# Performance work log

Measured on AMD Instinct MI355X. Metric: run time of the kernel, lower is better.

The kernel has to match this reference:

```python
"""Hybrid decoder layer: parallel forgetting-attention (FoX) and sliding-window GQA with attention sinks + ALiBi,
merged by per-channel sigmoid gates (Griffin-style), Mamba-style SiLU gate per branch, adaLN conditioning,
DeepNorm post-normalisation.

Inputs:  x (BATCH, SEQ, D_MODEL) float32, c (BATCH, D_MODEL) float32, per-layer parameters with leading DEPTH axis.
Output:  (BATCH, SEQ, D_MODEL).
"""
import jax, jax.numpy as jnp
from jax import lax
import numpy as np

D_MODEL = 2048
BATCH = 1
SEQ = 8192
DEPTH = 1

FOX_HEADS = 8
FOX_HEAD_DIM = 128
FOX_WIDTH = FOX_HEADS * FOX_HEAD_DIM
SWA_Q_HEADS = 16
SWA_KV_HEADS = 4
SWA_HEAD_DIM = 64
SWA_GROUP = SWA_Q_HEADS // SWA_KV_HEADS
SWA_WIDTH = SWA_Q_HEADS * SWA_HEAD_DIM
SWA_KV_WIDTH = SWA_KV_HEADS * SWA_HEAD_DIM
WINDOW = 128
Q_BLOCK = 128
LN_EPS = 1e-5
NEG_INF = -1e30
DEEPNORM_ALPHA = (2.0 * DEPTH) ** 0.25
DEEPNORM_BETA = (8.0 * DEPTH) ** -0.25

_SPLIT_SIZES = (FOX_WIDTH, FOX_WIDTH, FOX_WIDTH, FOX_HEADS,
                SWA_WIDTH, SWA_KV_WIDTH, SWA_KV_WIDTH,
                FOX_WIDTH, SWA_WIDTH,
                D_MODEL, D_MODEL)
IN_WIDTH = sum(_SPLIT_SIZES)
SPLIT_IDX = tuple(int(v) for v in np.cumsum(_SPLIT_SIZES)[:-1])


def _layer_norm(x):
    xf = x.astype(jnp.float32)
    mu = jnp.mean(xf, axis=-1, keepdims=True)
    var = jnp.mean(jnp.square(xf - mu), axis=-1, keepdims=True)
    return ((xf - mu) * lax.rsqrt(var + LN_EPS)).astype(x.dtype)


def _forgetting_attention(q, k, v, fgate_logit, b_f):
    B, S, H, Dh = q.shape
    log_f = jax.nn.log_sigmoid(fgate_logit.astype(jnp.float32) + b_f.astype(jnp.float32))
    cum = jnp.cumsum(log_f, axis=1)
    cum_k = cum.transpose(0, 2, 1)[:, :, None, :]
    nb = S // Q_BLOCK
    qb = q.reshape(B, nb, Q_BLOCK, H, Dh).transpose(1, 0, 2, 3, 4)
    cqb = cum.reshape(B, nb, Q_BLOCK, H).transpose(1, 0, 2, 3)
    qpos = jnp.arange(S, dtype=jnp.int32).reshape(nb, Q_BLOCK)
    kpos = jnp.arange(S, dtype=jnp.int32)
    scale = Dh ** -0.5

    def block(args):
        qi, ci, pi = args
        s = jnp.einsum('bqhd,bkhd->bhqk', qi, k).astype(jnp.float32) * scale
        s = s + ci.transpose(0, 2, 1)[..., None] - cum_k
        mask = kpos[None, :] <= pi[:, None]
        s = jnp.where(mask[None, None], s, NEG_INF)
        p = jax.nn.softmax(s, axis=-1).astype(v.dtype)
        return jnp.einsum('bhqk,bkhd->bqhd', p, v)

    out = lax.map(block, (qb, cqb, qpos))
    return out.transpose(1, 0, 2, 3, 4).reshape(B, S, H * Dh)


def _sliding_window_attention(q, k, v, sinks):
    B, S, HQ, d = q.shape
    nb = S // WINDOW
    qb = q.reshape(B, nb, WINDOW, SWA_KV_HEADS, SWA_GROUP, d)
    kb = k.reshape(B, nb, WINDOW, SWA_KV_HEADS, d)
    vb = v.reshape(B, nb, WINDOW, SWA_KV_HEADS, d)
    pad = ((0, 0), (1, 0), (0, 0), (0, 0), (0, 0))
    kk = jnp.concatenate([jnp.pad(kb, pad)[:, :-1], kb], axis=2)
    vv = jnp.concatenate([jnp.pad(vb, pad)[:, :-1], vb], axis=2)
    s = jnp.einsum('bnqhgd,bnkhd->bnhgqk', qb, kk).astype(jnp.float32) * (d ** -0.5)
    i = jnp.arange(WINDOW, dtype=jnp.int32)[:, None]
    j = jnp.arange(2 * WINDOW, dtype=jnp.int32)[None, :]
    dist = (i - j + WINDOW)
    n = jnp.arange(nb, dtype=jnp.int32)[:, None, None]
    kpos_abs = n * WINDOW - WINDOW + j[None]
    valid = (dist[None] >= 0) & (dist[None] < WINDOW) & (kpos_abs >= 0)
    slopes = 2.0 ** (-8.0 * (jnp.arange(HQ, dtype=jnp.float32) + 1.0) / HQ)
    slopes = slopes.reshape(SWA_KV_HEADS, SWA_GROUP)
    s = s - slopes[:, :, None, None] * dist.astype(jnp.float32)
    s = jnp.where(valid[None, :, None, None], s, NEG_INF)
    sink = jnp.broadcast_to(sinks.astype(jnp.float32).reshape(SWA_KV_HEADS, SWA_GROUP)[:, :, None, None],
                            s.shape[:-1] + (1,))
    p = jax.nn.softmax(jnp.concatenate([s, sink], axis=-1), axis=-1)[..., :-1].astype(v.dtype)
    out = jnp.einsum('bnhgqk,bnkhd->bnqhgd', p, vv)
    return out.reshape(B, S, HQ * d)


def setup_inputs(seed: int = 0) -> dict:
    key = jax.random.key(seed)
    ks = jax.random.split(key, 13)
    f32 = jnp.float32
    nrm = lambda k, shape, s: jax.random.normal(k, shape, f32) * s
    x = nrm(ks[0], (BATCH, SEQ, D_MODEL), 1.0)
    c = nrm(ks[1], (BATCH, D_MODEL), 1.0)
    w_ada = nrm(ks[2], (DEPTH, D_MODEL, 3 * D_MODEL), 0.5 * D_MODEL ** -0.5)
    b_ada = nrm(ks[3], (DEPTH, 3 * D_MODEL), 0.02)
    w_in = nrm(ks[4], (DEPTH, D_MODEL, IN_WIDTH), D_MODEL ** -0.5)
    b_f = jnp.linspace(2.0, 7.0, FOX_HEADS, dtype=f32)[None, :] + nrm(ks[5], (DEPTH, FOX_HEADS), 0.1)
    attn_sinks = nrm(ks[6], (DEPTH, SWA_Q_HEADS), 1.0)
    w_br_fox = nrm(ks[7], (DEPTH, FOX_WIDTH, D_MODEL), DEEPNORM_BETA * FOX_WIDTH ** -0.5)
    w_br_swa = nrm(ks[8], (DEPTH, SWA_WIDTH, D_MODEL), DEEPNORM_BETA * SWA_WIDTH ** -0.5)
    w_out = nrm(ks[9], (DEPTH, D_MODEL, D_MODEL), DEEPNORM_BETA * D_MODEL ** -0.5)
    ln_g = 1.0 + nrm(ks[10], (DEPTH, D_MODEL), 0.02)
    ln_b = nrm(ks[11], (DEPTH, D_MODEL), 0.02)
    return {"x": x, "c": c, "w_ada": w_ada, "b_ada": b_ada, "w_in": w_in, "b_f": b_f,
            "attn_sinks": attn_sinks, "w_br_fox": w_br_fox, "w_br_swa": w_br_swa,
            "w_out": w_out, "ln_g": ln_g, "ln_b": ln_b}


def reference(x, c, w_ada, b_ada, w_in, b_f, attn_sinks, w_br_fox, w_br_swa, w_out, ln_g, ln_b):
    B, S, D = x.shape
    for l in range(DEPTH):
        ada = c @ w_ada[l] + b_ada[l]
        shift, scale, gate = jnp.split(ada, 3, axis=-1)
        h = _layer_norm(x) * (1.0 + scale[:, None, :]) + shift[:, None, :]
        proj = h @ w_in[l]
        (fq, fk, fv, flog, sq, sk, sv, g_fox, g_swa, m_fox, m_swa) = jnp.split(proj, SPLIT_IDX, axis=-1)
        o_fox = _forgetting_attention(fq.reshape(B, S, FOX_HEADS, FOX_HEAD_DIM),
                                      fk.reshape(B, S, FOX_HEADS, FOX_HEAD_DIM),
                                      fv.reshape(B, S, FOX_HEADS, FOX_HEAD_DIM),
                                      flog, b_f[l])
        o_swa = _sliding_window_attention(sq.reshape(B, S, SWA_Q_HEADS, SWA_HEAD_DIM),
                                          sk.reshape(B, S, SWA_KV_HEADS, SWA_HEAD_DIM),
                                          sv.reshape(B, S, SWA_KV_HEADS, SWA_HEAD_DIM),
                                          attn_sinks[l])
        y_fox = (o_fox * jax.nn.silu(g_fox)) @ w_br_fox[l]
        y_swa = (o_swa * jax.nn.silu(g_swa)) @ w_br_swa[l]
        merged = jax.nn.sigmoid(m_fox) * y_fox + jax.nn.sigmoid(m_swa) * y_swa
        sub = merged @ w_out[l]
        z = DEEPNORM_ALPHA * x + gate[:, None, :] * sub
        x = _layer_norm(z) * ln_g[l] + ln_b[l]
    return x
```

## Files before the change

kernel.hip:

```cpp
#include <hip/hip_runtime.h>
#include <hip/hip_cooperative_groups.h>
#include <cstdio>
#include <cstdint>
#include <cmath>
namespace cg = cooperative_groups;
namespace pg8 {
#define PG8_LAS __attribute__((address_space(3)))
typedef unsigned short bf16_t;
typedef short bf16x8 __attribute__((ext_vector_type(8)));
typedef float f32x4 __attribute__((ext_vector_type(4)));
typedef unsigned u32x4 __attribute__((ext_vector_type(4)));
constexpr int BM = 256, BK = 64, HALF = 128, HTB = HALF * BK * 2  , STAGE_BYTES = 8 * HTB, NXCD = 8, WGM = 8;

__host__ __device__ __forceinline__ int lds_byte(int r, int c) { const int st = (r >> 4) * 2 + (c >> 5), rr = r & 15, cc = c & 31, ob = rr * 64 + cc * 2; return st * 1024 + (ob ^ (((ob >> 9) & 1) << 5)); }
__host__ __device__ __forceinline__ void stage_rc(int b, int& R, int& C) { const int st = b / 1024, sb = b % 1024, swz = sb ^ (((sb >> 9) & 1) << 5); R = (st >> 1) * 16 + swz / 64; C = (st & 1) * 32 + (swz % 64) / 2; }
__host__ __device__ __forceinline__ int perm32(int rho) { const int n = rho >> 4, i = rho & 15; return 8 * (i >> 2) + 4 * n + (i & 3); }

struct Unit { int pm, pn; };
struct Gemm { const bf16_t* A; const bf16_t* Bt; int M, N, K; };

struct StaticOrder {
    int nM, nN, nwg, G, c;
    __host__ __device__ void init(int M, int N, int G_, int c_) { nM = M / BM; nN = N / BM; nwg = nM * nN; G = G_; c = c_; }
    __host__ __device__ bool next(int i, Unit& u) const {
// ... 2 lines not shown
        const int nig = WGM * nN, gid = wgid / nig, fm = gid * WGM, gsz = (nM - fm) < WGM ? (nM - fm) : WGM;
        u.pm = fm + ((wgid % nig) % gsz); u.pn = (wgid % nig) / gsz; return true;
    }
    __device__ __forceinline__ void a_ready(const Unit&) const {}
    __device__ __forceinline__ void done(const Unit&) const {}
};

__device__ __forceinline__ unsigned cvt_pk_bf16(float lo, float hi) { unsigned r; asm volatile("v_cvt_pk_bf16_f32 %0, %1, %2" : "=v"(r) : "v"(lo), "v"(hi)); return r; }
typedef float f32x2 __attribute__((ext_vector_type(2)));

typedef unsigned u32x4e __attribute__((ext_vector_type(4)));
__device__ __forceinline__ float bf_lo(unsigned w) { return __builtin_bit_cast(float, w << 16); }
__device__ __forceinline__ float bf_hi(unsigned w) { return __builtin_bit_cast(float, w & 0xffff0000u); }
__device__ __forceinline__ float sigmoidf_fast(float x) { return __builtin_amdgcn_rcpf(1.0f + __builtin_amdgcn_exp2f(-1.4426950408889634f * x)); }
constexpr int LDP = 10752;
constexpr int C_FQ = 0, C_FK = 1024, C_FV = 2048, C_SQ = 3072, C_SK = 4096, C_SV = 4352, C_GF = 4608, C_GS = 5632, C_MF = 6656, C_MS = 8704;
constexpr float QS_FOX = 0.08838834764831845f * 1.4426950408889634f;
constexpr float QS_SWA = 0.125f * 1.4426950408889634f;

struct EpiProj {
    static constexpr bool PERM = true, AFTER_DRAIN = false;
    bf16_t* O;
    __device__ __forceinline__ void operator()(const f32x4 (&acc)[2][2][4][2], const Unit& u, int wr, int wc, int fr, int fq) const {
        const int pn = u.pn;
        int mode = 0; float sc = 1.f;
        if (pn < 4) sc = QS_FOX; else if (pn >= 12 && pn < 16) sc = QS_SWA; else if (pn >= 18 && pn < 26) mode = 1; else if (pn >= 26) mode = 2;
        const int row0 = u.pm * BM + wr * 64 + fr; const int col0 = pn * BM + wc * 32 + 8 * fq;
#pragma unroll
        for (int ai = 0; ai < 2; ++ai)
#pragma unroll
            for (int m = 0; m < 4; ++m) { bf16_t* rowp = O + (size_t)(row0 + ai * HALF + m * 16) * LDP + col0;
#pragma unroll
                for (int bj = 0; bj < 2; ++bj) { f32x4 v0 = acc[ai][bj][m][0], v1 = acc[ai][bj][m][1];
                    if (mode == 0) { v0 = v0 * sc; v1 = v1 * sc; }
                    else {
#pragma unroll
                        for (int e = 0; e < 4; ++e) { const float s0 = sigmoidf_fast(v0[e]), s1 = sigmoidf_fast(v1[e]); v0[e] = (mode == 1) ? v0[e] * s0 : s0; v1[e] = (mode == 1) ? v1[e] * s1 : s1; }
                    }
                    u32x4e w; w.x = cvt_pk_bf16(v0[0], v0[1]); w.y = cvt_pk_bf16(v0[2], v0[3]); w.z = cvt_pk_bf16(v1[0], v1[1]); w.w = cvt_pk_bf16(v1[2], v1[3]);
                    *(u32x4e*)(rowp + bj * HALF) = w; } }
    }
};
struct EpiPartial {
    static constexpr bool PERM = true, AFTER_DRAIN = false;
    float* part; const bf16_t* sig;
    __device__ __forceinline__ void operator()(const f32x4 (&acc)[2][2][4][2], const Unit& u, int wr, int wc, int fr, int fq) const {
        const int row0 = u.pm * BM + wr * 64 + fr; const int col0 = u.pn * BM + wc * 32 + 8 * fq;
#pragma unroll
        for (int ai = 0; ai < 2; ++ai)
#pragma unroll
            for (int m = 0; m < 4; ++m) { const size_t r = (size_t)(row0 + ai * HALF + m * 16);
#pragma unroll
                for (int bj = 0; bj < 2; ++bj) { const int c = col0 + bj * HALF;
                    const u32x4e s = *(const u32x4e*)(sig + r * LDP + c);
                    f32x4 v0 = acc[ai][bj][m][0], v1 = acc[ai][bj][m][1];
                    v0[0] *= bf_lo(s.x); v0[1] *= bf_hi(s.x); v0[2] *= bf_lo(s.y); v0[3] *= bf_hi(s.y);
                    v1[0] *= bf_lo(s.z); v1[1] *= bf_hi(s.z); v1[2] *= bf_lo(s.w); v1[3] *= bf_hi(s.w);
                    float* p = part + r * 2048 + c; *(f32x4*)p = v0; *(f32x4*)(p + 4) = v1; }
                asm volatile("" ::: "memory"); }
    }
};
struct EpiMerge {
    static constexpr bool PERM = true, AFTER_DRAIN = false;
    const float* part; const bf16_t* sig; bf16_t* O;
    __device__ __forceinline__ void operator()(const f32x4 (&acc)[2][2][4][2], const Unit& u, int wr, int wc, int fr, int fq) const {
        const int row0 = u.pm * BM + wr * 64 + fr; const int col0 = u.pn * BM + wc * 32 + 8 * fq;
#pragma unroll
        for (int ai = 0; ai < 2; ++ai)
#pragma unroll
            for (int m = 0; m < 4; ++m) { const size_t r = (size_t)(row0 + ai * HALF + m * 16);
#pragma unroll
                for (int bj = 0; bj < 2; ++bj) { const int c = col0 + bj * HALF;
                    const u32x4e s = *(const u32x4e*)(sig + r * LDP + c);
                    const float* p = part + r * 2048 + c; const f32x4 p0 = *(const f32x4*)p, p1 = *(const f32x4*)(p + 4);
                    f32x4 v0 = acc[ai][bj][m][0], v1 = acc[ai][bj][m][1];
                    v0[0] = p0[0] + v0[0] * bf_lo(s.x); v0[1] = p0[1] + v0[1] * bf_hi(s.x); v0[2] = p0[2] + v0[2] * bf_lo(s.y); v0[3] = p0[3] + v0[3] * bf_hi(s.y);
                    v1[0] = p1[0] + v1[0] * bf_lo(s.z); v1[1] = p1[1] + v1[1] * bf_hi(s.z); v1[2] = p1[2] + v1[2] * bf_lo(s.w); v1[3] = p1[3] + v1[3] * bf_hi(s.w);
                    u32x4e w; w.x = cvt_pk_bf16(v0[0], v0[1]); w.y = cvt_pk_bf16(v0[2], v0[3]); w.z = cvt_pk_bf16(v1[0], v1[1]); w.w = cvt_pk_bf16(v1[2], v1[3]);
                    *(u32x4e*)(O + r * 2048 + c) = w; }
                asm volatile("" ::: "memory"); }
    }
};
struct EpiZ {
    static constexpr bool PERM = true, AFTER_DRAIN = false;
    const float* x; const float* gate; float* z; float alpha;
    __device__ __forceinline__ void operator()(const f32x4 (&acc)[2][2][4][2], const Unit& u, int wr, int wc, int fr, int fq) const {
        const int row0 = u.pm * BM + wr * 64 + fr; const int col0 = u.pn * BM + wc * 32 + 8 * fq;
#pragma unroll
// ... 287 lines not shown
}

template <bool FOX>
__device__ __forceinline__ void naive_attn(const Args& a, LAS unsigned char* lds) {
    constexpr int D = FOX ? 128 : 64, NH = FOX ? 8 : 16;
    const int tid = threadIdx.x, lane = tid & 63, wave = tid >> 6, G = gridDim.x;
    const bf16* P = (const bf16*)(a.ws + WS_PROJ);
    const float* cum = (const float*)(a.ws + WS_CUM);
    const float* sinks = a.in[6];
    bf16* O = (bf16*)(a.ws + (FOX ? WS_AF : WS_AS));
    LAS float* qs = (LAS float*)(lds + wave * 1024);
    LAS float* ps = qs + 128;
    const int gw = blockIdx.x * NWAVES + wave, NGW = G * NWAVES;
    for (int row = gw; row < SEQ * NH; row += NGW) {
        const int t = row / NH, h = row % NH;
        const int cq = (FOX ? pg8::C_FQ : pg8::C_SQ) + h * D;
        const int ck = FOX ? (pg8::C_FK + h * D) : (pg8::C_SK + (h >> 2) * D);
        const int cv = FOX ? (pg8::C_FV + h * D) : (pg8::C_SV + (h >> 2) * D);
        const int cg = (FOX ? pg8::C_GF : pg8::C_GS) + h * D;
        if (FOX) { qs[2 * lane] = bf2f(P[(size_t)t * LDP + cq + 2 * lane]); qs[2 * lane + 1] = bf2f(P[(size_t)t * LDP + cq + 2 * lane + 1]); }
        else qs[lane] = bf2f(P[(size_t)t * LDP + cq + lane]);
        LDS_WAIT();
        const float Ft = FOX ? cum[h * SEQ + t] : 0.f;
        const float slope2 = FOX ? 0.f : exp2f(-8.0f * (float)(h + 1) / 16.0f) * LOG2E;
        const int lo = FOX ? 0 : (t - 127 > 0 ? t - 127 : 0);
        float mrun = NEG_BIG, l = 0.f, o0 = 0.f, o1 = 0.f;
        for (int s0 = lo; s0 <= t; s0 += 64) {
            const int s = s0 + lane; const bool valid = s <= t;
            float xv = NEG_BIG;
            if (valid) { const bf16* kr = P + (size_t)s * LDP + ck; float dot = 0.f;
                for (int d = 0; d < D; d += 8) { const v4u kk = *(const v4u*)(kr + d);
                    dot += qs[d] * pg8::bf_lo(kk.x) + qs[d + 1] * pg8::bf_hi(kk.x) + qs[d + 2] * pg8::bf_lo(kk.y) + qs[d + 3] * pg8::bf_hi(kk.y)
                         + qs[d + 4] * pg8::bf_lo(kk.z) + qs[d + 5] * pg8::bf_hi(kk.z) + qs[d + 6] * pg8::bf_lo(kk.w) + qs[d + 7] * pg8::bf_hi(kk.w); }
                xv = FOX ? dot + (Ft - cum[h * SEQ + s]) * LOG2E : dot - slope2 * (float)(t - s); }
            const float mx = wave_max(xv), mnew = fmaxf(mrun, mx), alpha = exp2f(mrun - mnew);
            const float p = valid ? exp2f(xv - mnew) : 0.f;
            l = l * alpha + wave_sum(p); o0 *= alpha; o1 *= alpha; mrun = mnew;
            ps[lane] = p; LDS_WAIT();
            const int nj = (t - s0 + 1) < 64 ? (t - s0 + 1) : 64;
            for (int j = 0; j < nj; ++j) { const float pj = ps[j]; const bf16* vr = P + (size_t)(s0 + j) * LDP + cv;
                if (FOX) { const unsigned vv = *(const unsigned*)(vr + 2 * lane); o0 += pj * pg8::bf_lo(vv); o1 += pj * pg8::bf_hi(vv); }
                else o0 += pj * bf2f(vr[lane]); }
            LDS_WAIT();
        }
        if (!FOX) l += exp2f(sinks[h] * LOG2E - mrun);
        const float inv = 1.f / l;
        if (FOX) { const unsigned gg = *(const unsigned*)(P + (size_t)t * LDP + cg + 2 * lane);
            *(unsigned*)(O + (size_t)t * 1024 + h * D + 2 * lane) = pk2(o0 * inv * pg8::bf_lo(gg), o1 * inv * pg8::bf_hi(gg)); }
        else O[(size_t)t * 1024 + h * D + lane] = (bf16)f2bf(o0 * inv * bf2f(P[(size_t)t * LDP + cg + lane]));
    }
}

__device__ __forceinline__ void phase_ln_out(const Args& a) {
    const int tid = threadIdx.x, lane = tid & 63, wave = tid >> 6, G = gridDim.x;
    const float* lng = a.in[10]; const float* lnb = a.in[11];
    const int gw = blockIdx.x * NWAVES + wave, NGW = G * NWAVES;
    for (int m = gw; m < SEQ; m += NGW) {
        f32x4* zr = (f32x4*)(a.out + (size_t)m * DM) + lane;
        f32x4 v[8]; float s = 0.f;
#pragma unroll
        for (int j = 0; j < 8; ++j) { v[j] = zr[64 * j]; s += (v[j].x + v[j].y) + (v[j].z + v[j].w); }
        const float mean = wave_sum(s) * (1.f / DM); float s2 = 0.f;
#pragma unroll
        for (int j = 0; j < 8; ++j) { v[j] = v[j] - mean; s2 += (v[j].x * v[j].x + v[j].y * v[j].y) + (v[j].z * v[j].z + v[j].w * v[j].w); }
// ... 73 lines not shown


typedef short s16x4 __attribute__((ext_vector_type(4)));
typedef short v4i16_t __attribute__((ext_vector_type(4)));
typedef float f32x2_t __attribute__((ext_vector_type(2)));
typedef __bf16 bf16x2_t __attribute__((ext_vector_type(2)));
#define MFMA32(a, b, c) __builtin_amdgcn_mfma_f32_32x32x16_bf16((a), (b), (c), 0, 0, 0)
__device__ __forceinline__ s16x4 vtr(LAS const unsigned char* p) { return __builtin_bit_cast(s16x4, __builtin_amdgcn_ds_read_tr16_b64_v4i16((LAS v4i16_t*)p)); }
__device__ __forceinline__ unsigned cvtpk(float lo, float hi) { f32x2_t v = {lo, hi}; bf16x2_t b = __builtin_convertvector(v, bf16x2_t); return __builtin_bit_cast(unsigned, b); }
__device__ __forceinline__ float xor32_max(float v) { auto rr = __builtin_amdgcn_permlane32_swap(__float_as_uint(v), __float_as_uint(v), false, false); return fmaxf(__uint_as_float(rr[0]), __uint_as_float(rr[1])); }
__device__ __forceinline__ float xor32_sum(float v) { auto rr = __builtin_amdgcn_permlane32_swap(__float_as_uint(v), __float_as_uint(v), false, false); return __uint_as_float(rr[0]) + __uint_as_float(rr[1]); }
__device__ __forceinline__ int crow(int i, int h) { return (i & 3) + 8 * (i >> 2) + 4 * h; }

template <bool FOX> struct AC {
    static constexpr int D = FOX ? 128 : 64, NDS = D / 16, NDB = D / 32;
    static constexpr int KSTR = D * 2 + 16, VSTR = FOX ? 320 : 192;
    static constexpr int OFF_K = 0, OFF_V = 128 * KSTR, OFF_B = OFF_V + 128 * VSTR, END = OFF_B + 512;
    static constexpr int CPR = D / 8, NCH = 128 * CPR / NTHREADS;
    static constexpr int W = FOX ? (1 << 30) : 128;
};

template <bool FOX>
__device__ __forceinline__ bool attn_tileA(LAS const unsigned char* Kb, LAS const float* Bb,
                                           const bf16x8 (&qf)[AC<FOX>::NDS], f32x16 (&oT)[AC<FOX>::NDB], float& m, float& l, bf16x8 (&pf)[2][2],
                                           int ka, int ta, int lane, float slope2) {
    typedef AC<FOX> C;
    const int dmax = ta + 31 - ka, dmin = ta - ka - 63;
    if (dmax < 0 || dmin >= C::W) return false;
    const bool need_mask = (dmin < 0) || (dmax >= C::W);
    const int r = lane & 31, h = lane >> 5;
    f32x16 s0, s1;
    if (FOX) {
#pragma unroll
        for (int g4 = 0; g4 < 4; ++g4) { const f32x4 b0 = *(LAS const f32x4*)(Bb + 8 * g4 + 4 * h), b1 = *(LAS const f32x4*)(Bb + 32 + 8 * g4 + 4 * h);
#pragma unroll
            for (int e = 0; e < 4; ++e) { s0[4 * g4 + e] = b0[e]; s1[4 * g4 + e] = b1[e]; } }
    } else {
#pragma unroll
        for (int i = 0; i < 16; ++i) { s0[i] = 0.f; s1[i] = 0.f; }
    }
    LAS const unsigned char* kp = Kb + r * C::KSTR + h * 16;
#pragma unroll
    for (int ds = 0; ds < C::NDS; ++ds) {
        const bf16x8 k0 = *(LAS const bf16x8*)(kp + ds * 32), k1 = *(LAS const bf16x8*)(kp + 32 * C::KSTR + ds * 32);
        s0 = MFMA32(k0, qf[ds], s0); s1 = MFMA32(k1, qf[ds], s1);
    }
    const int tl = ta + r - ka;
    if (!FOX) {
#pragma unroll
        for (int i = 0; i < 16; ++i) { const float d0 = (float)(tl - crow(i, h)); s0[i] -= slope2 * d0; s1[i] -= slope2 * (d0 - 32.f); }
    }
    if (need_mask) {
#pragma unroll
        for (int i = 0; i < 16; ++i) { const int d0 = tl - crow(i, h), d1 = d0 - 32;
            if (d0 < 0 || d0 >= C::W) s0[i] = -1e30f;
            if (d1 < 0 || d1 >= C::W) s1[i] = -1e30f; }
    }
    float mx = fmaxf(s0[0], s1[0]);
#pragma unroll
// ... 9 lines not shown
    for (int db = 0; db < C::NDB; ++db) oT[db] = oT[db] * alpha;
#pragma unroll
    for (int s = 0; s < 2; ++s) {
        v4u a, b;
        a.x = cvtpk(s0[8 * s], s0[8 * s + 1]); a.y = cvtpk(s0[8 * s + 2], s0[8 * s + 3]); a.z = cvtpk(s0[8 * s + 4], s0[8 * s + 5]); a.w = cvtpk(s0[8 * s + 6], s0[8 * s + 7]);
        b.x = cvtpk(s1[8 * s], s1[8 * s + 1]); b.y = cvtpk(s1[8 * s + 2], s1[8 * s + 3]); b.z = cvtpk(s1[8 * s + 4], s1[8 * s + 5]); b.w = cvtpk(s1[8 * s + 6], s1[8 * s + 7]);
        pf[0][s] = __builtin_bit_cast(bf16x8, a); pf[1][s] = __builtin_bit_cast(bf16x8, b);
    }
    return true;
}
template <bool FOX>
__device__ __forceinline__ void attn_tileB(LAS const unsigned char* Vb, f32x16 (&oT)[AC<FOX>::NDB], const bf16x8 (&pf)[2][2], int lane) {
    typedef AC<FOX> C;
    const int h = lane >> 5;
    const int i16 = lane & 15, qq = i16 >> 2, pp = i16 & 3, blk = (lane >> 4) & 1;
    LAS const unsigned char* vp = Vb + (4 * h + qq) * C::VSTR + (16 * blk + 4 * pp) * 2;
#pragma unroll
    for (int db = 0; db < C::NDB; ++db)
#pragma unroll
        for (int b = 0; b < 2; ++b)
#pragma unroll
            for (int s = 0; s < 2; ++s) {
                const s16x4 lo = vtr(vp + (32 * b + 16 * s) * C::VSTR + 64 * db), hi = vtr(vp + (32 * b + 16 * s + 8) * C::VSTR + 64 * db);
                const bf16x8 va = __builtin_shufflevector(lo, hi, 0, 1, 2, 3, 4, 5, 6, 7);
                oT[db] = MFMA32(va, pf[b][s], oT[db]);
            }
}

template <bool FOX>
__device__ __forceinline__ void stage_load(v4u (&kr)[AC<FOX>::NCH], v4u (&vr)[AC<FOX>::NCH], const bf16* Pk, const bf16* Pv, int key0, int tid) {
    typedef AC<FOX> C;
#pragma unroll
    for (int i = 0; i < C::NCH; ++i) { const int c = tid + NTHREADS * i, row = c / C::CPR, ch = c % C::CPR; const size_t off = (size_t)(key0 + row) * LDP + ch * 8;
        kr[i] = *(const v4u*)(Pk + off); vr[i] = *(const v4u*)(Pv + off); }
}
template <bool FOX>
__device__ __forceinline__ void stage_store(const v4u (&kr)[AC<FOX>::NCH], const v4u (&vr)[AC<FOX>::NCH], LAS unsigned char* lds, int tid) {
    typedef AC<FOX> C;
#pragma unroll
    for (int i = 0; i < C::NCH; ++i) { const int c = tid + NTHREADS * i, row = c / C::CPR, ch = c % C::CPR;
        *(LAS v4u*)(lds + C::OFF_K + row * C::KSTR + ch * 16) = kr[i]; *(LAS v4u*)(lds + C::OFF_V + row * C::VSTR + ch * 16) = vr[i]; }
}

__device__ __forceinline__ void fox_unit(const Args& a, LAS unsigned char* lds, int hd, int qb) {
    typedef AC<true> C;
    const int tid = threadIdx.x, lane = tid & 63, wave = __builtin_amdgcn_readfirstlane(tid >> 6), rg = wave & 3, g = wave >> 2;
    const int r = lane & 31, hh = lane >> 5;
    const bf16* P = (const bf16*)(a.ws + WS_PROJ);
    const bf16* Pq = P + pg8::C_FQ + hd * 128; const bf16* Pk = P + pg8::C_FK + hd * 128; const bf16* Pv = P + pg8::C_FV + hd * 128; const bf16* Pg = P + pg8::C_GF + hd * 128;
    const float* cumh = (const float*)(a.ws + WS_CUM) + (size_t)hd * SEQ;
    bf16* O = (bf16*)(a.ws + WS_AF);
    const int q0 = 128 * qb, tq = q0 + 32 * rg + r;
    bf16x8 qf[C::NDS];
#pragma unroll
    for (int ds = 0; ds < C::NDS; ++ds) qf[ds] = *(const bf16x8*)(Pq + (size_t)tq * LDP + ds * 16 + hh * 8);
    const float Fq0 = cumh[q0];
    f32x16 oT[C::NDB];
#pragma unroll
    for (int db = 0; db < C::NDB; ++db)
#pragma unroll
        for (int i = 0; i < 16; ++i) oT[db][i] = 0.f;
    float m = -1e20f, l = 0.f;
    v4u kr[C::NCH], vr[C::NCH]; float breg = 0.f;
    stage_load<true>(kr, vr, Pk, Pv, 0, tid); if (tid < 128) breg = cumh[tid];
    LAS float* ldsB = (LAS float*)(lds + C::OFF_B);
    for (int s = 0; s <= qb; ++s) {
        __syncthreads();
        stage_store<true>(kr, vr, lds, tid); if (tid < 128) ldsB[tid] = (Fq0 - breg) * LOG2E;
        __syncthreads();
        bf16x8 pf[2][2];
        const bool act = attn_tileA<true>(lds + C::OFF_K + 64 * g * C::KSTR, ldsB + 64 * g, qf, oT, m, l, pf, 128 * s + 64 * g, q0 + 32 * rg, lane, 0.f);
        if (s < qb) { stage_load<true>(kr, vr, Pk, Pv, 128 * (s + 1), tid); if (tid < 128) breg = cumh[128 * (s + 1) + tid]; }
        if (act) attn_tileB<true>(lds + C::OFF_V + 64 * g * C::VSTR, oT, pf, lane);
    }
    __syncthreads();
    LAS float* mg = (LAS float*)lds + rg * (66 * 64) + lane;
    if (g == 1) {
#pragma unroll
        for (int db = 0; db < C::NDB; ++db)
#pragma unroll
            for (int i = 0; i < 16; ++i) mg[(db * 16 + i) * 64] = oT[db][i];
        mg[64 * 64] = m; mg[65 * 64] = l;
    }
    __syncthreads();
    if (g == 0) {
        const float m1 = mg[64 * 64], l1 = mg[65 * 64], mt = fmaxf(m, m1), a0 = __builtin_amdgcn_exp2f(m - mt), a1 = __builtin_amdgcn_exp2f(m1 - mt);
        const float inv = 1.0f / xor32_sum(a0 * l + a1 * l1);
        const float s0 = a0 * inv, s1 = a1 * inv;
#pragma unroll
        for (int db = 0; db < C::NDB; ++db)
#pragma unroll
            for (int g4 = 0; g4 < 4; ++g4) { const int d = 32 * db + 8 * g4 + 4 * hh;
                asm volatile("" ::: "memory");
                const v2u gg = *(const v2u*)(Pg + (size_t)tq * LDP + d);
                const float o0 = (s0 * oT[db][4 * g4] + s1 * mg[(db * 16 + 4 * g4) * 64]) * pg8::bf_lo(gg.x), o1 = (s0 * oT[db][4 * g4 + 1] + s1 * mg[(db * 16 + 4 * g4 + 1) * 64]) * pg8::bf_hi(gg.x);
                const float o2 = (s0 * oT[db][4 * g4 + 2] + s1 * mg[(db * 16 + 4 * g4 + 2) * 64]) * pg8::bf_lo(gg.y), o3 = (s0 * oT[db][4 * g4 + 3] + s1 * mg[(db * 16 + 4 * g4 + 3) * 64]) * pg8::bf_hi(gg.y);
                v2u w; w.x = cvtpk(o0, o1); w.y = cvtpk(o2, o3);
                *(v2u*)(O + (size_t)tq * 1024 + hd * 128 + d) = w; }
    }
}

__device__ __forceinline__ void swa_unit(const Args& a, LAS unsigned char* lds, int nb, int hp) {
    typedef AC<false> C;
    const int tid = threadIdx.x, lane = tid & 63, wave = __builtin_amdgcn_readfirstlane(tid >> 6), rg = wave & 3, g = wave >> 2;
    const int r = lane & 31, hh = lane >> 5;
    const int head = 2 * hp + g, kvh = hp >> 1;
    const bf16* P = (const bf16*)(a.ws + WS_PROJ);
    const bf16* Pq = P + pg8::C_SQ + head * 64; const bf16* Pk = P + pg8::C_SK + kvh * 64; const bf16* Pv = P + pg8::C_SV + kvh * 64; const bf16* Pg = P + pg8::C_GS + head * 64;
    bf16* O = (bf16*)(a.ws + WS_AS);
    const int q0 = 128 * nb, tq = q0 + 32 * rg + r;
    const float slope2 = exp2f(-8.0f * (float)(head + 1) / 16.0f) * LOG2E;
    bf16x8 qf[C::NDS];
#pragma unroll
    for (int ds = 0; ds < C::NDS; ++ds) qf[ds] = *(const bf16x8*)(Pq + (size_t)tq * LDP + ds * 16 + hh * 8);
    f32x16 oT[C::NDB];
#pragma unroll
    for (int db = 0; db < C::NDB; ++db)
#pragma unroll
        for (int i = 0; i < 16; ++i) oT[db][i] = 0.f;
    float m = -1e20f, l = 0.f;
    v4u kr[C::NCH], vr[C::NCH];
    const int sfirst = nb > 0 ? nb - 1 : 0;
    stage_load<false>(kr, vr, Pk, Pv, 128 * sfirst, tid);
    for (int s = sfirst; s <= nb; ++s) {
        __syncthreads();
        stage_store<false>(kr, vr, lds, tid);
        __syncthreads();
        if (s < nb) stage_load<false>(kr, vr, Pk, Pv, 128 * (s + 1), tid);
#pragma unroll 1
        for (int jt = 0; jt < 2; ++jt)
        { bf16x8 pf[2][2];
            if (attn_tileA<false>(lds + C::OFF_K + 64 * jt * C::KSTR, nullptr, qf, oT, m, l, pf, 128 * s + 64 * jt, q0 + 32 * rg, lane, slope2))
                attn_tileB<false>(lds + C::OFF_V + 64 * jt * C::VSTR, oT, pf, lane); }
    }
    const float inv = 1.0f / (xor32_sum(l) + __builtin_amdgcn_exp2f(a.in[6][head] * LOG2E - m));
#pragma unroll
    for (int db = 0; db < C::NDB; ++db)
#pragma unroll
        for (int g4 = 0; g4 < 4; ++g4) { const int d = 32 * db + 8 * g4 + 4 * hh;
            const v2u gg = *(const v2u*)(Pg + (size_t)tq * LDP + d);
            const float o0 = oT[db][4 * g4] * inv * pg8::bf_lo(gg.x), o1 = oT[db][4 * g4 + 1] * inv * pg8::bf_hi(gg.x), o2 = oT[db][4 * g4 + 2] * inv * pg8::bf_lo(gg.y), o3 = oT[db][4 * g4 + 3] * inv * pg8::bf_hi(gg.y);
            v2u w; w.x = cvtpk(o0, o1); w.y = cvtpk(o2, o3);
            *(v2u*)(O + (size_t)tq * 1024 + head * 64 + d) = w; }
}

#ifndef ATTN_FOX_FAST
#define ATTN_FOX_FAST 1
#endif
#ifndef ATTN_SWA_FAST
#define ATTN_SWA_FAST 1
#endif
__device__ __forceinline__ void phase_attn(const Args& a, LAS unsigned char* lds) {
    const int G = gridDim.x;
#if ATTN_FOX_FAST
    for (int p = blockIdx.x; p < 256; p += G) { const int hd = p & 7, j = p >> 3;
// ... 28 lines not shown
#define SEAM() do { if (one) xcd_barrier(bar); } while (0)
    if (IN(0)) { phase0(args, lds); SEAM_CG(); }
    if (IN(1)) { phase1(args, lds); SEAM(); }
    if (IN(2)) {
        if (blockIdx.x < 8) scan_head(args, lds, blockIdx.x);
        pg8::Gemm g{(const pg8::bf16_t*)(ws + WS_H), (const pg8::bf16_t*)(ws + WS_WIN_T), SEQ, LDP, DM};
        pg8::StaticOrder S; S.init(SEQ, LDP, gridDim.x, (int)blockIdx.x);
        pg8::EpiProj E{(pg8::bf16_t*)(ws + WS_PROJ)};
        pg8::gemm_phase<pg8::EpiProj, pg8::StaticOrder, true, true>(lds, g, S, E);
        SEAM();
    }
    if (IN(3)) { phase_attn(args, lds); SEAM(); }
    if (IN(4)) {
        pg8::StaticOrder S; S.init(SEQ, DM, gridDim.x, (int)blockIdx.x);
        { pg8::Gemm g{(const pg8::bf16_t*)(ws + WS_AF), (const pg8::bf16_t*)(ws + WS_WBF_T), SEQ, DM, 1024};
          pg8::EpiPartial E{args.out, (const pg8::bf16_t*)(ws + WS_PROJ) + pg8::C_MF};
          pg8::gemm_phase<pg8::EpiPartial, pg8::StaticOrder, true, true>(lds, g, S, E); }
        __syncthreads();
        { pg8::Gemm g{(const pg8::bf16_t*)(ws + WS_AS), (const pg8::bf16_t*)(ws + WS_WBS_T), SEQ, DM, 1024};
          pg8::EpiMerge E{args.out, (const pg8::bf16_t*)(ws + WS_PROJ) + pg8::C_MS, (pg8::bf16_t*)(ws + WS_H)};
          pg8::gemm_phase<pg8::EpiMerge, pg8::StaticOrder, true, true>(lds, g, S, E); }
        SEAM();
    }
    if (IN(5)) {
        pg8::StaticOrder S; S.init(SEQ, DM, gridDim.x, (int)blockIdx.x);
        pg8::Gemm g{(const pg8::bf16_t*)(ws + WS_H), (const pg8::bf16_t*)(ws + WS_WOUT_T), SEQ, DM, DM};
        pg8::EpiZ E{args.in[0], (const float*)(ws + WS_ADA) + 2 * DM, args.out, DN_ALPHA};
        pg8::gemm_phase<pg8::EpiZ, pg8::StaticOrder, true, true>(lds, g, S, E);
        SEAM();
    }
    if (IN(6)) { phase_ln_out(args); }
#undef IN
#undef SEAM
#undef SEAM_CG
}
// ... 36 lines not shown
```

Measured before the change: 897.6 us.

## Store projections head-major and DMA K/V tiles into double-buffered swizzled LDS

The projection GEMM epilogue now writes each projection slice (FoX q/k/v, SWA q/k/v, gates, merge sigmoids) into separate head-major contiguous regions instead of one wide row-major buffer, so attention K/V tiles are contiguous per head. The FoX and SWA attention units replace the register-staged load/store with direct global-to-LDS DMA (global_load_lds_dwordx4) into double-buffered, XOR-swizzled LDS tiles, removing one barrier per step and overlapping the next tile's load with compute. In exchange the epilogue stores become strided per head, the swizzle must match the MFMA read patterns, and LDS use doubles.

```diff
diff --git a/kernel.hip b/kernel.hip
--- a/kernel.hip
+++ b/kernel.hip
@@ -40,6 +40,9 @@
 __device__ __forceinline__ float bf_hi(unsigned w) { return __builtin_bit_cast(float, w & 0xffff0000u); }
 __device__ __forceinline__ float sigmoidf_fast(float x) { return __builtin_amdgcn_rcpf(1.0f + __builtin_amdgcn_exp2f(-1.4426950408889634f * x)); }
 constexpr int LDP = 10752;
+constexpr int SEQ_ = 8192;
+constexpr size_t R_FQ = 0, R_FK = (size_t)SEQ_ * 1024, R_FV = (size_t)2 * SEQ_ * 1024, R_SQ = (size_t)3 * SEQ_ * 1024, R_SK = (size_t)4 * SEQ_ * 1024, R_SV = R_SK + (size_t)SEQ_ * 256,
+                 R_GF = R_SV + (size_t)SEQ_ * 256, R_GS = R_GF + (size_t)SEQ_ * 1024, R_MF = R_GS + (size_t)SEQ_ * 1024, R_MS = R_MF + (size_t)SEQ_ * 2048;
 constexpr int C_FQ = 0, C_FK = 1024, C_FV = 2048, C_SQ = 3072, C_SK = 4096, C_SV = 4352, C_GF = 4608, C_GS = 5632, C_MF = 6656, C_MS = 8704;
 constexpr float QS_FOX = 0.08838834764831845f * 1.4426950408889634f;
 constexpr float QS_SWA = 0.125f * 1.4426950408889634f;
@@ -50,21 +53,28 @@
     __device__ __forceinline__ void operator()(const f32x4 (&acc)[2][2][4][2], const Unit& u, int wr, int wc, int fr, int fq) const {
         const int pn = u.pn;
         int mode = 0; float sc = 1.f;
-        if (pn < 4) sc = QS_FOX; else if (pn >= 12 && pn < 16) sc = QS_SWA; else if (pn >= 18 && pn < 26) mode = 1; else if (pn >= 26) mode = 2;
-        const int row0 = u.pm * BM + wr * 64 + fr; const int col0 = pn * BM + wc * 32 + 8 * fq;
-#pragma unroll
-        for (int ai = 0; ai < 2; ++ai)
-#pragma unroll
-            for (int m = 0; m < 4; ++m) { bf16_t* rowp = O + (size_t)(row0 + ai * HALF + m * 16) * LDP + col0;
-#pragma unroll
-                for (int bj = 0; bj < 2; ++bj) { f32x4 v0 = acc[ai][bj][m][0], v1 = acc[ai][bj][m][1];
+        size_t boff; int c0, rs, hsh;
+        if (pn < 12) { const int t = pn >> 2; boff = (size_t)t * SEQ_ * 1024; c0 = t * 1024; rs = 128; hsh = 7; if (t == 0) sc = QS_FOX; }
+        else if (pn < 16) { boff = (size_t)3 * SEQ_ * 1024; c0 = 3072; rs = 64; hsh = 6; sc = QS_SWA; }
+        else if (pn < 18) { boff = (size_t)4 * SEQ_ * 1024 + (size_t)(pn - 16) * SEQ_ * 256; c0 = 4096 + (pn - 16) * 256; rs = 64; hsh = 6; }
+        else if (pn < 26) { const int t = (pn - 18) >> 2; boff = (size_t)4 * SEQ_ * 1024 + (size_t)SEQ_ * 512 + (size_t)t * SEQ_ * 1024; c0 = 4608 + t * 1024; rs = 1024; hsh = 31; mode = 1; }
+        else { const int t = (pn - 26) >> 3; boff = (size_t)6 * SEQ_ * 1024 + (size_t)SEQ_ * 512 + (size_t)t * SEQ_ * 2048; c0 = 6656 + t * 2048; rs = 2048; hsh = 31; mode = 2; }
+        const int row0 = u.pm * BM + wr * 64 + fr; const int crel0 = pn * BM + wc * 32 + 8 * fq - c0;
+#pragma unroll
+        for (int bj = 0; bj < 2; ++bj) { const int crel = crel0 + bj * HALF;
+            const int head = (hsh == 31) ? 0 : (crel >> hsh), d = (hsh == 31) ? crel : (crel & ((1 << hsh) - 1));
+            bf16_t* colp = O + boff + (size_t)head * SEQ_ * rs + d;
+#pragma unroll
+            for (int ai = 0; ai < 2; ++ai)
+#pragma unroll
+                for (int m = 0; m < 4; ++m) { f32x4 v0 = acc[ai][bj][m][0], v1 = acc[ai][bj][m][1];
                     if (mode == 0) { v0 = v0 * sc; v1 = v1 * sc; }
                     else {
 #pragma unroll
                         for (int e = 0; e < 4; ++e) { const float s0 = sigmoidf_fast(v0[e]), s1 = sigmoidf_fast(v1[e]); v0[e] = (mode == 1) ? v0[e] * s0 : s0; v1[e] = (mode == 1) ? v1[e] * s1 : s1; }
                     }
                     u32x4e w; w.x = cvt_pk_bf16(v0[0], v0[1]); w.y = cvt_pk_bf16(v0[2], v0[3]); w.z = cvt_pk_bf16(v1[0], v1[1]); w.w = cvt_pk_bf16(v1[2], v1[3]);
-                    *(u32x4e*)(rowp + bj * HALF) = w; } }
+                    *(u32x4e*)(colp + (size_t)(row0 + ai * HALF + m * 16) * rs) = w; } }
     }
 };
 struct EpiPartial {
@@ -78,7 +88,7 @@
             for (int m = 0; m < 4; ++m) { const size_t r = (size_t)(row0 + ai * HALF + m * 16);
 #pragma unroll
                 for (int bj = 0; bj < 2; ++bj) { const int c = col0 + bj * HALF;
-                    const u32x4e s = *(const u32x4e*)(sig + r * LDP + c);
+                    const u32x4e s = *(const u32x4e*)(sig + r * 2048 + c);
                     f32x4 v0 = acc[ai][bj][m][0], v1 = acc[ai][bj][m][1];
                     v0[0] *= bf_lo(s.x); v0[1] *= bf_hi(s.x); v0[2] *= bf_lo(s.y); v0[3] *= bf_hi(s.y);
                     v1[0] *= bf_lo(s.z); v1[1] *= bf_hi(s.z); v1[2] *= bf_lo(s.w); v1[3] *= bf_hi(s.w);
@@ -97,7 +107,7 @@
             for (int m = 0; m < 4; ++m) { const size_t r = (size_t)(row0 + ai * HALF + m * 16);
 #pragma unroll
                 for (int bj = 0; bj < 2; ++bj) { const int c = col0 + bj * HALF;
-                    const u32x4e s = *(const u32x4e*)(sig + r * LDP + c);
+                    const u32x4e s = *(const u32x4e*)(sig + r * 2048 + c);
                     const float* p = part + r * 2048 + c; const f32x4 p0 = *(const f32x4*)p, p1 = *(const f32x4*)(p + 4);
                     f32x4 v0 = acc[ai][bj][m][0], v1 = acc[ai][bj][m][1];
                     v0[0] = p0[0] + v0[0] * bf_lo(s.x); v0[1] = p0[1] + v0[1] * bf_hi(s.x); v0[2] = p0[2] + v0[2] * bf_lo(s.y); v0[3] = p0[3] + v0[3] * bf_hi(s.y);
@@ -415,12 +425,12 @@
     const int gw = blockIdx.x * NWAVES + wave, NGW = G * NWAVES;
     for (int row = gw; row < SEQ * NH; row += NGW) {
         const int t = row / NH, h = row % NH;
-        const int cq = (FOX ? pg8::C_FQ : pg8::C_SQ) + h * D;
-        const int ck = FOX ? (pg8::C_FK + h * D) : (pg8::C_SK + (h >> 2) * D);
-        const int cv = FOX ? (pg8::C_FV + h * D) : (pg8::C_SV + (h >> 2) * D);
-        const int cg = (FOX ? pg8::C_GF : pg8::C_GS) + h * D;
-        if (FOX) { qs[2 * lane] = bf2f(P[(size_t)t * LDP + cq + 2 * lane]); qs[2 * lane + 1] = bf2f(P[(size_t)t * LDP + cq + 2 * lane + 1]); }
-        else qs[lane] = bf2f(P[(size_t)t * LDP + cq + lane]);
+        const bf16* Qr = P + (FOX ? pg8::R_FQ : pg8::R_SQ) + ((size_t)h * SEQ + t) * D;
+        const bf16* Kb = P + (FOX ? pg8::R_FK + (size_t)h * SEQ * D : pg8::R_SK + (size_t)(h >> 2) * SEQ * D);
+        const bf16* Vb = P + (FOX ? pg8::R_FV + (size_t)h * SEQ * D : pg8::R_SV + (size_t)(h >> 2) * SEQ * D);
+        const bf16* Gr = P + (FOX ? pg8::R_GF : pg8::R_GS) + (size_t)t * 1024 + h * D;
+        if (FOX) { qs[2 * lane] = bf2f(Qr[2 * lane]); qs[2 * lane + 1] = bf2f(Qr[2 * lane + 1]); }
+        else qs[lane] = bf2f(Qr[lane]);
         LDS_WAIT();
         const float Ft = FOX ? cum[h * SEQ + t] : 0.f;
         const float slope2 = FOX ? 0.f : exp2f(-8.0f * (float)(h + 1) / 16.0f) * LOG2E;
@@ -429,7 +439,7 @@
         for (int s0 = lo; s0 <= t; s0 += 64) {
             const int s = s0 + lane; const bool valid = s <= t;
             float xv = NEG_BIG;
-            if (valid) { const bf16* kr = P + (size_t)s * LDP + ck; float dot = 0.f;
+            if (valid) { const bf16* kr = Kb + (size_t)s * D; float dot = 0.f;
                 for (int d = 0; d < D; d += 8) { const v4u kk = *(const v4u*)(kr + d);
                     dot += qs[d] * pg8::bf_lo(kk.x) + qs[d + 1] * pg8::bf_hi(kk.x) + qs[d + 2] * pg8::bf_lo(kk.y) + qs[d + 3] * pg8::bf_hi(kk.y)
                          + qs[d + 4] * pg8::bf_lo(kk.z) + qs[d + 5] * pg8::bf_hi(kk.z) + qs[d + 6] * pg8::bf_lo(kk.w) + qs[d + 7] * pg8::bf_hi(kk.w); }
@@ -439,16 +449,16 @@
             l = l * alpha + wave_sum(p); o0 *= alpha; o1 *= alpha; mrun = mnew;
             ps[lane] = p; LDS_WAIT();
             const int nj = (t - s0 + 1) < 64 ? (t - s0 + 1) : 64;
-            for (int j = 0; j < nj; ++j) { const float pj = ps[j]; const bf16* vr = P + (size_t)(s0 + j) * LDP + cv;
+            for (int j = 0; j < nj; ++j) { const float pj = ps[j]; const bf16* vr = Vb + (size_t)(s0 + j) * D;
                 if (FOX) { const unsigned vv = *(const unsigned*)(vr + 2 * lane); o0 += pj * pg8::bf_lo(vv); o1 += pj * pg8::bf_hi(vv); }
                 else o0 += pj * bf2f(vr[lane]); }
             LDS_WAIT();
         }
         if (!FOX) l += exp2f(sinks[h] * LOG2E - mrun);
         const float inv = 1.f / l;
-        if (FOX) { const unsigned gg = *(const unsigned*)(P + (size_t)t * LDP + cg + 2 * lane);
+        if (FOX) { const unsigned gg = *(const unsigned*)(Gr + 2 * lane);
             *(unsigned*)(O + (size_t)t * 1024 + h * D + 2 * lane) = pk2(o0 * inv * pg8::bf_lo(gg), o1 * inv * pg8::bf_hi(gg)); }
-        else O[(size_t)t * 1024 + h * D + lane] = (bf16)f2bf(o0 * inv * bf2f(P[(size_t)t * LDP + cg + lane]));
+        else O[(size_t)t * 1024 + h * D + lane] = (bf16)f2bf(o0 * inv * bf2f(Gr[lane]));
     }
 }
 
@@ -552,11 +562,27 @@
 
 template <bool FOX> struct AC {
     static constexpr int D = FOX ? 128 : 64, NDS = D / 16, NDB = D / 32;
-    static constexpr int KSTR = D * 2 + 16, VSTR = FOX ? 320 : 192;
-    static constexpr int OFF_K = 0, OFF_V = 128 * KSTR, OFF_B = OFF_V + 128 * VSTR, END = OFF_B + 512;
-    static constexpr int CPR = D / 8, NCH = 128 * CPR / NTHREADS;
+    static constexpr int ROWB = D * 2;
+    static constexpr int OFF_K = 0, OFF_V = 128 * ROWB, OFF_B = 2 * 128 * ROWB, BUF = OFF_B + 512;
+    static constexpr int CPR = D / 8;
+    static constexpr int NP = (128 * CPR / 64) / NWAVES;
     static constexpr int W = FOX ? (1 << 30) : 128;
+    __device__ static __forceinline__ int swzK(int row) { return FOX ? (row & 15) : ((row >> 1) & 7); }
+    __device__ static __forceinline__ int swzV(int row) { return FOX ? (row & 3) : ((row >> 1) & 1); }
 };
+__device__ __forceinline__ void glds16(const void* gsrc, unsigned lds_dst) { unsigned keep;
+    asm volatile("s_mov_b32 %0, m0\n\ts_mov_b32 m0, %2\n\ts_nop 0\n\tglobal_load_lds_dwordx4 %1, off\n\ts_mov_b32 m0, %0" : "=&s"(keep) : "v"(gsrc), "s"(lds_dst) : "memory"); }
+#define WAIT_ALL_BAR() asm volatile("s_waitcnt vmcnt(0) lgkmcnt(0)\n\ts_barrier" ::: "memory")
+template <bool FOX>
+__device__ __forceinline__ void dma_step(const bf16* Pk, const bf16* Pv, int key0, unsigned ldsbuf, int wave, int lane) {
+    typedef AC<FOX> C;
+#pragma unroll
+    for (int i = 0; i < C::NP; ++i) { const int piece = wave * C::NP + i, L = piece * 64 + lane, row = L / C::CPR, cp = L % C::CPR;
+        const int kc = cp ^ C::swzK(row), vc = ((((cp >> 2) ^ C::swzV(row)) << 2) | (cp & 3));
+        const size_t ro = (size_t)(key0 + row) * C::D;
+        glds16(Pk + ro + kc * 8, (unsigned)__builtin_amdgcn_readfirstlane(ldsbuf + C::OFF_K + piece * 1024));
+        glds16(Pv + ro + vc * 8, (unsigned)__builtin_amdgcn_readfirstlane(ldsbuf + C::OFF_V + piece * 1024)); }
+}
 
 template <bool FOX>
 __device__ __forceinline__ bool attn_tileA(LAS const unsigned char* Kb, LAS const float* Bb,
@@ -577,10 +603,10 @@
 #pragma unroll
         for (int i = 0; i < 16; ++i) { s0[i] = 0.f; s1[i] = 0.f; }
     }
-    LAS const unsigned char* kp = Kb + r * C::KSTR + h * 16;
+    LAS const unsigned char* kp = Kb + r * C::ROWB; const int kx = (h ^ C::swzK(r)) * 16;
 #pragma unroll
     for (int ds = 0; ds < C::NDS; ++ds) {
-        const bf16x8 k0 = *(LAS const bf16x8*)(kp + ds * 32), k1 = *(LAS const bf16x8*)(kp + 32 * C::KSTR + ds * 32);
+        const bf16x8 k0 = *(LAS const bf16x8*)(kp + (kx ^ (ds * 32))), k1 = *(LAS const bf16x8*)(kp + 32 * C::ROWB + (kx ^ (ds * 32)));
         s0 = MFMA32(k0, qf[ds], s0); s1 = MFMA32(k1, qf[ds], s1);
     }
     const int tl = ta + r - ka;
@@ -620,32 +646,19 @@
     typedef AC<FOX> C;
     const int h = lane >> 5;
     const int i16 = lane & 15, qq = i16 >> 2, pp = i16 & 3, blk = (lane >> 4) & 1;
-    LAS const unsigned char* vp = Vb + (4 * h + qq) * C::VSTR + (16 * blk + 4 * pp) * 2;
-#pragma unroll
-    for (int db = 0; db < C::NDB; ++db)
+    const int l0 = (4 * h + qq) * C::ROWB + C::swzV(qq) * 64 + 32 * blk + 8 * pp;
+#pragma unroll
+    for (int db = 0; db < C::NDB; ++db) {
+        LAS const unsigned char* vp = Vb + (l0 ^ (db * 64));
 #pragma unroll
         for (int b = 0; b < 2; ++b)
 #pragma unroll
             for (int s = 0; s < 2; ++s) {
-                const s16x4 lo = vtr(vp + (32 * b + 16 * s) * C::VSTR + 64 * db), hi = vtr(vp + (32 * b + 16 * s + 8) * C::VSTR + 64 * db);
+                const s16x4 lo = vtr(vp + (32 * b + 16 * s) * C::ROWB), hi = vtr(vp + (32 * b + 16 * s + 8) * C::ROWB);
                 const bf16x8 va = __builtin_shufflevector(lo, hi, 0, 1, 2, 3, 4, 5, 6, 7);
                 oT[db] = MFMA32(va, pf[b][s], oT[db]);
             }
-}
-
-template <bool FOX>
-__device__ __forceinline__ void stage_load(v4u (&kr)[AC<FOX>::NCH], v4u (&vr)[AC<FOX>::NCH], const bf16* Pk, const bf16* Pv, int key0, int tid) {
-    typedef AC<FOX> C;
-#pragma unroll
-    for (int i = 0; i < C::NCH; ++i) { const int c = tid + NTHREADS * i, row = c / C::CPR, ch = c % C::CPR; const size_t off = (size_t)(key0 + row) * LDP + ch * 8;
-        kr[i] = *(const v4u*)(Pk + off); vr[i] = *(const v4u*)(Pv + off); }
-}
-template <bool FOX>
-__device__ __forceinline__ void stage_store(const v4u (&kr)[AC<FOX>::NCH], const v4u (&vr)[AC<FOX>::NCH], LAS unsigned char* lds, int tid) {
-    typedef AC<FOX> C;
-#pragma unroll
-    for (int i = 0; i < C::NCH; ++i) { const int c = tid + NTHREADS * i, row = c / C::CPR, ch = c % C::CPR;
-        *(LAS v4u*)(lds + C::OFF_K + row * C::KSTR + ch * 16) = kr[i]; *(LAS v4u*)(lds + C::OFF_V + row * C::VSTR + ch * 16) = vr[i]; }
+    }
 }
 
 __device__ __forceinline__ void fox_unit(const Args& a, LAS unsigned char* lds, int hd, int qb) {
@@ -653,13 +666,13 @@
     const int tid = threadIdx.x, lane = tid & 63, wave = __builtin_amdgcn_readfirstlane(tid >> 6), rg = wave & 3, g = wave >> 2;
     const int r = lane & 31, hh = lane >> 5;
     const bf16* P = (const bf16*)(a.ws + WS_PROJ);
-    const bf16* Pq = P + pg8::C_FQ + hd * 128; const bf16* Pk = P + pg8::C_FK + hd * 128; const bf16* Pv = P + pg8::C_FV + hd * 128; const bf16* Pg = P + pg8::C_GF + hd * 128;
+    const bf16* Pq = P + pg8::R_FQ + (size_t)hd * SEQ * 128; const bf16* Pk = P + pg8::R_FK + (size_t)hd * SEQ * 128; const bf16* Pv = P + pg8::R_FV + (size_t)hd * SEQ * 128; const bf16* Pg = P + pg8::R_GF + hd * 128;
     const float* cumh = (const float*)(a.ws + WS_CUM) + (size_t)hd * SEQ;
     bf16* O = (bf16*)(a.ws + WS_AF);
     const int q0 = 128 * qb, tq = q0 + 32 * rg + r;
     bf16x8 qf[C::NDS];
 #pragma unroll
-    for (int ds = 0; ds < C::NDS; ++ds) qf[ds] = *(const bf16x8*)(Pq + (size_t)tq * LDP + ds * 16 + hh * 8);
+    for (int ds = 0; ds < C::NDS; ++ds) qf[ds] = *(const bf16x8*)(Pq + (size_t)tq * C::D + ds * 16 + hh * 8);
     const float Fq0 = cumh[q0];
     f32x16 oT[C::NDB];
 #pragma unroll
@@ -667,19 +680,24 @@
 #pragma unroll
         for (int i = 0; i < 16; ++i) oT[db][i] = 0.f;
     float m = -1e20f, l = 0.f;
-    v4u kr[C::NCH], vr[C::NCH]; float breg = 0.f;
-    stage_load<true>(kr, vr, Pk, Pv, 0, tid); if (tid < 128) breg = cumh[tid];
-    LAS float* ldsB = (LAS float*)(lds + C::OFF_B);
+    const unsigned lds0 = (unsigned)(uintptr_t)lds;
+    float breg = 0.f;
+    dma_step<true>(Pk, Pv, 0, lds0, wave, lane);
+    if (tid < 128) { breg = cumh[tid]; ((LAS float*)(lds + C::OFF_B))[tid] = (Fq0 - breg) * LOG2E; }
+    WAIT_ALL_BAR();
+#pragma unroll
+    for (int ds = 0; ds < C::NDS; ++ds) asm volatile("" : "+v"(qf[ds]));
     for (int s = 0; s <= qb; ++s) {
-        __syncthreads();
-        stage_store<true>(kr, vr, lds, tid); if (tid < 128) ldsB[tid] = (Fq0 - breg) * LOG2E;
-        __syncthreads();
+        const int cur = (s & 1) * C::BUF, nxt = C::BUF - cur;
+        { const int nk = 128 * (s + 1) < SEQ - 128 ? 128 * (s + 1) : SEQ - 128; breg = cumh[nk + (tid & 127)]; }
+        if (s < qb) dma_step<true>(Pk, Pv, 128 * (s + 1), lds0 + nxt, wave, lane);
         bf16x8 pf[2][2];
-        const bool act = attn_tileA<true>(lds + C::OFF_K + 64 * g * C::KSTR, ldsB + 64 * g, qf, oT, m, l, pf, 128 * s + 64 * g, q0 + 32 * rg, lane, 0.f);
-        if (s < qb) { stage_load<true>(kr, vr, Pk, Pv, 128 * (s + 1), tid); if (tid < 128) breg = cumh[128 * (s + 1) + tid]; }
-        if (act) attn_tileB<true>(lds + C::OFF_V + 64 * g * C::VSTR, oT, pf, lane);
-    }
-    __syncthreads();
+        if (attn_tileA<true>(lds + cur + C::OFF_K + 64 * g * C::ROWB, (LAS const float*)(lds + cur + C::OFF_B) + 64 * g, qf, oT, m, l, pf, 128 * s + 64 * g, q0 + 32 * rg, lane, 0.f))
+            attn_tileB<true>(lds + cur + C::OFF_V + 64 * g * C::ROWB, oT, pf, lane);
+        const float bval = (Fq0 - breg) * LOG2E; asm volatile("" :: "v"(bval));
+        if (s < qb && tid < 128) ((LAS float*)(lds + nxt + C::OFF_B))[tid] = bval;
+        WAIT_ALL_BAR();
+    }
     LAS float* mg = (LAS float*)lds + rg * (66 * 64) + lane;
     if (g == 1) {
 #pragma unroll
@@ -698,12 +716,13 @@
 #pragma unroll
             for (int g4 = 0; g4 < 4; ++g4) { const int d = 32 * db + 8 * g4 + 4 * hh;
                 asm volatile("" ::: "memory");
-                const v2u gg = *(const v2u*)(Pg + (size_t)tq * LDP + d);
+                const v2u gg = *(const v2u*)(Pg + (size_t)tq * 1024 + d);
                 const float o0 = (s0 * oT[db][4 * g4] + s1 * mg[(db * 16 + 4 * g4) * 64]) * pg8::bf_lo(gg.x), o1 = (s0 * oT[db][4 * g4 + 1] + s1 * mg[(db * 16 + 4 * g4 + 1) * 64]) * pg8::bf_hi(gg.x);
                 const float o2 = (s0 * oT[db][4 * g4 + 2] + s1 * mg[(db * 16 + 4 * g4 + 2) * 64]) * pg8::bf_lo(gg.y), o3 = (s0 * oT[db][4 * g4 + 3] + s1 * mg[(db * 16 + 4 * g4 + 3) * 64]) * pg8::bf_hi(gg.y);
                 v2u w; w.x = cvtpk(o0, o1); w.y = cvtpk(o2, o3);
                 *(v2u*)(O + (size_t)tq * 1024 + hd * 128 + d) = w; }
     }
+    __syncthreads();
 }
 
 __device__ __forceinline__ void swa_unit(const Args& a, LAS unsigned char* lds, int nb, int hp) {
@@ -712,39 +731,41 @@
     const int r = lane & 31, hh = lane >> 5;
     const int head = 2 * hp + g, kvh = hp >> 1;
     const bf16* P = (const bf16*)(a.ws + WS_PROJ);
-    const bf16* Pq = P + pg8::C_SQ + head * 64; const bf16* Pk = P + pg8::C_SK + kvh * 64; const bf16* Pv = P + pg8::C_SV + kvh * 64; const bf16* Pg = P + pg8::C_GS + head * 64;
+    const bf16* Pq = P + pg8::R_SQ + (size_t)head * SEQ * 64; const bf16* Pk = P + pg8::R_SK + (size_t)kvh * SEQ * 64; const bf16* Pv = P + pg8::R_SV + (size_t)kvh * SEQ * 64; const bf16* Pg = P + pg8::R_GS + head * 64;
     bf16* O = (bf16*)(a.ws + WS_AS);
     const int q0 = 128 * nb, tq = q0 + 32 * rg + r;
     const float slope2 = exp2f(-8.0f * (float)(head + 1) / 16.0f) * LOG2E;
     bf16x8 qf[C::NDS];
 #pragma unroll
-    for (int ds = 0; ds < C::NDS; ++ds) qf[ds] = *(const bf16x8*)(Pq + (size_t)tq * LDP + ds * 16 + hh * 8);
+    for (int ds = 0; ds < C::NDS; ++ds) qf[ds] = *(const bf16x8*)(Pq + (size_t)tq * C::D + ds * 16 + hh * 8);
     f32x16 oT[C::NDB];
 #pragma unroll
     for (int db = 0; db < C::NDB; ++db)
 #pragma unroll
         for (int i = 0; i < 16; ++i) oT[db][i] = 0.f;
     float m = -1e20f, l = 0.f;
-    v4u kr[C::NCH], vr[C::NCH];
+    const unsigned lds0 = (unsigned)(uintptr_t)lds;
     const int sfirst = nb > 0 ? nb - 1 : 0;
-    stage_load<false>(kr, vr, Pk, Pv, 128 * sfirst, tid);
+    dma_step<false>(Pk, Pv, 128 * sfirst, lds0, wave, lane);
+    WAIT_ALL_BAR();
+#pragma unroll
+    for (int ds = 0; ds < C::NDS; ++ds) asm volatile("" : "+v"(qf[ds]));
     for (int s = sfirst; s <= nb; ++s) {
-        __syncthreads();
-        stage_store<false>(kr, vr, lds, tid);
-        __syncthreads();
-        if (s < nb) stage_load<false>(kr, vr, Pk, Pv, 128 * (s + 1), tid);
+        const int cur = ((s - sfirst) & 1) * C::BUF, nxt = C::BUF - cur;
+        if (s < nb) dma_step<false>(Pk, Pv, 128 * (s + 1), lds0 + nxt, wave, lane);
 #pragma unroll 1
         for (int jt = 0; jt < 2; ++jt)
         { bf16x8 pf[2][2];
-            if (attn_tileA<false>(lds + C::OFF_K + 64 * jt * C::KSTR, nullptr, qf, oT, m, l, pf, 128 * s + 64 * jt, q0 + 32 * rg, lane, slope2))
-                attn_tileB<false>(lds + C::OFF_V + 64 * jt * C::VSTR, oT, pf, lane); }
+            if (attn_tileA<false>(lds + cur + C::OFF_K + 64 * jt * C::ROWB, nullptr, qf, oT, m, l, pf, 128 * s + 64 * jt, q0 + 32 * rg, lane, slope2))
+                attn_tileB<false>(lds + cur + C::OFF_V + 64 * jt * C::ROWB, oT, pf, lane); }
+        WAIT_ALL_BAR();
     }
     const float inv = 1.0f / (xor32_sum(l) + __builtin_amdgcn_exp2f(a.in[6][head] * LOG2E - m));
 #pragma unroll
     for (int db = 0; db < C::NDB; ++db)
 #pragma unroll
         for (int g4 = 0; g4 < 4; ++g4) { const int d = 32 * db + 8 * g4 + 4 * hh;
-            const v2u gg = *(const v2u*)(Pg + (size_t)tq * LDP + d);
+            const v2u gg = *(const v2u*)(Pg + (size_t)tq * 1024 + d);
             const float o0 = oT[db][4 * g4] * inv * pg8::bf_lo(gg.x), o1 = oT[db][4 * g4 + 1] * inv * pg8::bf_hi(gg.x), o2 = oT[db][4 * g4 + 2] * inv * pg8::bf_lo(gg.y), o3 = oT[db][4 * g4 + 3] * inv * pg8::bf_hi(gg.y);
             v2u w; w.x = cvtpk(o0, o1); w.y = cvtpk(o2, o3);
             *(v2u*)(O + (size_t)tq * 1024 + head * 64 + d) = w; }
@@ -803,11 +824,11 @@
     if (IN(4)) {
         pg8::StaticOrder S; S.init(SEQ, DM, gridDim.x, (int)blockIdx.x);
         { pg8::Gemm g{(const pg8::bf16_t*)(ws + WS_AF), (const pg8::bf16_t*)(ws + WS_WBF_T), SEQ, DM, 1024};
-          pg8::EpiPartial E{args.out, (const pg8::bf16_t*)(ws + WS_PROJ) + pg8::C_MF};
+          pg8::EpiPartial E{args.out, (const pg8::bf16_t*)(ws + WS_PROJ) + pg8::R_MF};
           pg8::gemm_phase<pg8::EpiPartial, pg8::StaticOrder, true, true>(lds, g, S, E); }
         __syncthreads();
         { pg8::Gemm g{(const pg8::bf16_t*)(ws + WS_AS), (const pg8::bf16_t*)(ws + WS_WBS_T), SEQ, DM, 1024};
-          pg8::EpiMerge E{args.out, (const pg8::bf16_t*)(ws + WS_PROJ) + pg8::C_MS, (pg8::bf16_t*)(ws + WS_H)};
+          pg8::EpiMerge E{args.out, (const pg8::bf16_t*)(ws + WS_PROJ) + pg8::R_MS, (pg8::bf16_t*)(ws + WS_H)};
           pg8::gemm_phase<pg8::EpiMerge, pg8::StaticOrder, true, true>(lds, g, S, E); }
         SEAM();
     }
```

After: 854.4 us. 4.8% less time.
